# Kernel tuning notes

Measured on AMD Instinct MI355X. Metric: run time of the kernel, lower is better.

The kernel has to match this reference:

```python
"""Hybrid chunk-causal streaming-encoder trunk: 4 interleaved layers.

Layer i uses token mixer (i mod 2): 0 -> gated linear attention (GLA, chunked,
low-rank data-dependent gate), 1 -> DeepSeek-sparse-attention (DSA) style
indexer + top-k gathered MQA/MLA-latent softmax attention with a shared T5
relative-position bias. Every layer: x += mixer(rmsnorm(x)); x += swiglu(rmsnorm(x)).
A final RMSNorm is applied at the end.

Input x: (BATCH, SEQ, D_MODEL) float32. Output: (BATCH, SEQ, D_MODEL).
Chunk-causal: frame t reads every frame of its own CHUNK-sized chunk and all
earlier frames.
"""
import math
import jax, jax.numpy as jnp
from jax import lax

D_MODEL = 2048
BATCH = 4
SEQ = 4096
DEPTH = 4

CHUNK = 64
N_MIXERS = 2
RMS_EPS = 1e-6

GLA_HEADS = 4
GLA_QK = D_MODEL // 2
GLA_V = D_MODEL
GLA_DK = GLA_QK // GLA_HEADS
GLA_DV = GLA_V // GLA_HEADS
GLA_GATE_RANK = 16
GLA_GATE_TAU = 16.0
GLA_IN = 2 * GLA_QK + 2 * GLA_V + GLA_GATE_RANK

DSA_HEADS = 16
DSA_LATENT = 256
DSA_DV = D_MODEL // DSA_HEADS
IDX_HEADS = 16
IDX_DIM = 128
TOPK_MAX = 256
Q_BLOCK = 128
DSA_IN = DSA_HEADS * DSA_LATENT + DSA_LATENT + IDX_HEADS * IDX_DIM + IDX_DIM + IDX_HEADS

REL_BUCKETS = 32
REL_MAX_DIST = 128

D_FF = -(-8 * D_MODEL // (3 * 256)) * 256

N_GLA = (DEPTH + 1) // 2
N_DSA = DEPTH // 2


def rmsnorm(x, g):
    xf = x.astype(jnp.float32)
    y = xf * lax.rsqrt(jnp.mean(xf * xf, axis=-1, keepdims=True) + RMS_EPS)
    return (y * g.astype(jnp.float32)).astype(x.dtype)


def t5_bucket(rel):
    """T5 bidirectional log-spaced bucket of rel = key_pos - query_pos (int32)."""
    nb = REL_BUCKETS // 2
    max_exact = nb // 2
    ret = (rel > 0).astype(jnp.int32) * nb
    n = jnp.abs(rel)
    large = max_exact + (jnp.log(jnp.maximum(n, 1).astype(jnp.float32) / max_exact)
                         / math.log(REL_MAX_DIST / max_exact) * (nb - max_exact)).astype(jnp.int32)
    large = jnp.minimum(large, nb - 1)
    return ret + jnp.where(n < max_exact, n, large)


def gla_mixer(h, w_in, w_a2, b_a, g_norm, w_out):
    """Chunk-causal GLA: every frame of chunk c reads the gated state S after chunk c."""
    B, T, _ = h.shape
    proj = h @ w_in
    q, k, v, g, a = jnp.split(proj, [GLA_QK, 2 * GLA_QK, 2 * GLA_QK + GLA_V, 2 * GLA_QK + 2 * GLA_V], axis=-1)
    q = q.reshape(B, T, GLA_HEADS, GLA_DK) * (GLA_DK ** -0.5)
    k = k.reshape(B, T, GLA_HEADS, GLA_DK)
    v = v.reshape(B, T, GLA_HEADS, GLA_DV)
    log_alpha = jax.nn.log_sigmoid((a @ w_a2 + b_a).astype(jnp.float32)) / GLA_GATE_TAU
    log_alpha = log_alpha.reshape(B, T, GLA_HEADS, GLA_DK)
    nc = T // CHUNK

    def to_chunks(z):
        return jnp.moveaxis(z.reshape(B, nc, CHUNK, *z.shape[2:]), 1, 0)

    def step(state, xs):
        qc, kc, vc, lac = xs
        lcum = jnp.cumsum(lac, axis=1)
        ltot = lcum[:, -1]
        kd = kc.astype(jnp.float32) * jnp.exp(ltot[:, None] - lcum)
        state = state * jnp.exp(ltot)[..., None] + jnp.einsum('bchk,bchv->bhkv', kd, vc.astype(jnp.float32))
        oc = jnp.einsum('bchk,bhkv->bchv', qc.astype(jnp.float32), state)
        return state, oc

    s0 = jnp.zeros((B, GLA_HEADS, GLA_DK, GLA_DV), jnp.float32)
    _, o = lax.scan(step, s0, (to_chunks(q), to_chunks(k), to_chunks(v), to_chunks(log_alpha)))
    o = jnp.moveaxis(o, 0, 1).reshape(B, T, GLA_HEADS, GLA_DV)
    o = rmsnorm(o, g_norm).reshape(B, T, GLA_V).astype(h.dtype)
    o = o * jax.nn.silu(g)
    return o @ w_out


def dsa_mixer(h, w_in, kv_norm, kidx_norm, w_uv, w_out, rel_bias):
    """Indexer-selected top-k sparse attention over a shared key/value latent."""
    B, T, _ = h.shape
    proj = h @ w_in
    s1 = DSA_HEADS * DSA_LATENT
    s2 = s1 + DSA_LATENT
    s3 = s2 + IDX_HEADS * IDX_DIM
    s4 = s3 + IDX_DIM
    q, c, qi, ki, wi = jnp.split(proj, [s1, s2, s3, s4], axis=-1)
    q = q.reshape(B, T, DSA_HEADS, DSA_LATENT)
    c = rmsnorm(c, kv_norm)
    qi = qi.reshape(B, T, IDX_HEADS, IDX_DIM)
    ki = rmsnorm(ki, kidx_norm).astype(jnp.float32)
    wi = wi * (IDX_HEADS ** -0.5)
    k_sel = min(TOPK_MAX, T // 4)
    pos = jnp.arange(T, dtype=jnp.int32)
    key_chunk = pos // CHUNK
    nb = T // Q_BLOCK
    c32 = c.astype(jnp.float32)
    w_uv32 = w_uv.astype(jnp.float32)

    def blk(z):
        return jnp.moveaxis(z.reshape(B, nb, Q_BLOCK, *z.shape[2:]), 1, 0)

    def attend(xs):
        qb, qib, wib, tq = xs
        sc = jax.nn.relu(jnp.einsum('bqhd,bsd->bqhs', qib.astype(jnp.float32), ki) * (IDX_DIM ** -0.5))
        score = jnp.einsum('bqhs,bqh->bqs', sc, wib.astype(jnp.float32))
        q_chunk = tq // CHUNK
        adm = key_chunk[None, :] <= q_chunk[:, None]
        score = jnp.where(adm[None], score, -jnp.inf)
        _, idx = lax.top_k(score, k_sel)
        c_sel = jax.vmap(lambda cb, ib: cb[ib])(c32, idx)
        logits = jnp.einsum('bqhd,bqkd->bqhk', qb.astype(jnp.float32), c_sel) * (DSA_LATENT ** -0.5)
        bias = rel_bias.astype(jnp.float32)[t5_bucket(idx - tq[None, :, None])]
        logits = logits + jnp.swapaxes(bias, -1, -2)
        valid = (idx // CHUNK) <= q_chunk[None, :, None]
        logits = jnp.where(valid[:, :, None, :], logits, -jnp.inf)
        p = jax.nn.softmax(logits, axis=-1)
        ob = jnp.einsum('bqhk,bqkd->bqhd', p, c_sel)
        return jnp.einsum('bqhd,hde->bqhe', ob, w_uv32)

    o = lax.map(attend, (blk(q), blk(qi), blk(wi), pos.reshape(nb, Q_BLOCK)))
    o = jnp.moveaxis(o, 0, 1).reshape(B, T, DSA_HEADS * DSA_DV).astype(h.dtype)
    return o @ w_out


def swiglu(h, w1, w3, w2):
    return (jax.nn.silu(h @ w1) * (h @ w3)) @ w2


def setup_inputs(seed: int = 0) -> dict:
    key = jax.random.key(seed)
    ks = jax.random.split(key, 24)
    f32 = jnp.float32

    def nrm(k, shape, scale):
        return jax.random.normal(k, shape, f32) * scale

    out_scale = (2.0 * DEPTH) ** -0.5
    return {
        "x": nrm(ks[0], (BATCH, SEQ, D_MODEL), 1.0),
        "norm_mix": 1.0 + nrm(ks[1], (DEPTH, D_MODEL), 0.05),
        "norm_ffn": 1.0 + nrm(ks[2], (DEPTH, D_MODEL), 0.05),
        "norm_final": 1.0 + nrm(ks[3], (D_MODEL,), 0.05),
        "gla_w_in": nrm(ks[4], (N_GLA, D_MODEL, GLA_IN), D_MODEL ** -0.5),
        "gla_w_a2": nrm(ks[5], (N_GLA, GLA_GATE_RANK, GLA_QK), GLA_GATE_RANK ** -0.5),
        "gla_b_a": nrm(ks[6], (N_GLA, GLA_QK), 0.1),
        "gla_g_norm": 1.0 + nrm(ks[7], (N_GLA, GLA_DV), 0.05),
        "gla_w_out": nrm(ks[8], (N_GLA, GLA_V, D_MODEL), GLA_V ** -0.5 * out_scale),
        "dsa_w_in": nrm(ks[9], (N_DSA, D_MODEL, DSA_IN), D_MODEL ** -0.5),
        "dsa_kv_norm": 1.0 + nrm(ks[10], (N_DSA, DSA_LATENT), 0.05),
        "dsa_kidx_norm": 1.0 + nrm(ks[11], (N_DSA, IDX_DIM), 0.05),
        "dsa_w_uv": nrm(ks[12], (N_DSA, DSA_HEADS, DSA_LATENT, DSA_DV), DSA_LATENT ** -0.5),
        "dsa_w_out": nrm(ks[13], (N_DSA, DSA_HEADS * DSA_DV, D_MODEL), (DSA_HEADS * DSA_DV) ** -0.5 * out_scale),
        "rel_bias": nrm(ks[14], (REL_BUCKETS, DSA_HEADS), 0.5),
        "ffn_w1": nrm(ks[15], (DEPTH, D_MODEL, D_FF), D_MODEL ** -0.5),
        "ffn_w3": nrm(ks[16], (DEPTH, D_MODEL, D_FF), D_MODEL ** -0.5),
        "ffn_w2": nrm(ks[17], (DEPTH, D_FF, D_MODEL), D_FF ** -0.5 * out_scale),
    }


def reference(x, norm_mix, norm_ffn, norm_final,
              gla_w_in, gla_w_a2, gla_b_a, gla_g_norm, gla_w_out,
              dsa_w_in, dsa_kv_norm, dsa_kidx_norm, dsa_w_uv, dsa_w_out,
              rel_bias, ffn_w1, ffn_w3, ffn_w2):
    for i in range(DEPTH):
        h = rmsnorm(x, norm_mix[i])
        j = i // N_MIXERS
        if i % N_MIXERS == 0:
            y = gla_mixer(h, gla_w_in[j], gla_w_a2[j], gla_b_a[j], gla_g_norm[j], gla_w_out[j])
        else:
            y = dsa_mixer(h, dsa_w_in[j], dsa_kv_norm[j], dsa_kidx_norm[j], dsa_w_uv[j], dsa_w_out[j], rel_bias)
        x = x + y
        x = x + swiglu(rmsnorm(x, norm_ffn[i]), ffn_w1[i], ffn_w3[i], ffn_w2[i])
    return rmsnorm(x, norm_final)
```

## Files before the change

kernel.hip:

```cpp
#include <hip/hip_runtime.h>
#include <hip/hip_cooperative_groups.h>
#include <cstdio>
#include <cstdint>
namespace cg = cooperative_groups;

#ifndef PH_MASK
#define PH_MASK 0xFFFF
#endif
#define PHON(k) ((PH_MASK >> (k)) & 1)
#ifndef REP_MASK
#define REP_MASK 0
#endif
#ifndef MK_MULTI
#define MK_MULTI 0
#endif

#define LAS __attribute__((address_space(3)))
typedef unsigned short bf16_t;
typedef short bf16x8 __attribute__((ext_vector_type(8)));
typedef short s16x4 __attribute__((ext_vector_type(4)));
typedef float f32x4 __attribute__((ext_vector_type(4)));
typedef float f32x16 __attribute__((ext_vector_type(16)));
typedef unsigned u32x4 __attribute__((ext_vector_type(4)));
typedef unsigned u32x2 __attribute__((ext_vector_type(2)));
// ... 1 lines not shown

constexpr int NB = 4, T = 4096, M = NB * T, D = 2048, FF = 5632;
constexpr int P1_LD = 4352, P1_Q = 0, P1_K = 1024, P1_G = 2048, P1_A = 4096;
constexpr int P2_LD = 6656, P2_Q = 0, P2_C = 4096, P2_QI = 4352, P2_KI = 6400, P2_WI = 6528;
constexpr float RMS_EPS = 1e-6f;

constexpr size_t MiB = 1u << 20;
constexpr size_t WS_W = 1 * MiB;
constexpr size_t GLA_STRIDE = 33 * MiB, GLA_WINA = 0, GLA_WV = 17 * MiB, GLA_WOUT = 25 * MiB;
constexpr size_t DSA_BASE = WS_W + 66 * MiB, DSA_STRIDE = 36 * MiB, DSA_WIN = 0, DSA_WUV = 26 * MiB, DSA_WOUT = 28 * MiB;
constexpr size_t FFN_BASE = WS_W + 138 * MiB, FFN_STRIDE = 66 * MiB, FFN_W13 = 0, FFN_W2 = 44 * MiB;
constexpr size_t WS_H = 403 * MiB, WS_P = 467 * MiB, WS_VT = 603 * MiB, WS_X2 = 675 * MiB;
constexpr size_t WS_KDT = WS_X2, WS_DEC = WS_X2 + 32 * MiB, WS_O = WS_X2 + 33 * MiB;
constexpr size_t WS_CN = WS_X2, WS_KI = WS_X2 + 8 * MiB, WS_WI = WS_X2 + 12 * MiB, WS_IDX = WS_X2 + 13 * MiB, WS_OB = WS_X2 + 29 * MiB;
constexpr size_t WS_XR = 832 * MiB;
constexpr size_t WS_END = 896 * MiB;
constexpr int LDS_BYTES = 163840, LDS_CTL = 163584;

struct Params { const float* in[18]; float* out; unsigned char* ws; int ph_lo, ph_hi; };
struct Ctx { int tid, lane, wave, bid, G; unsigned char* ws; };

__device__ __forceinline__ float bf2f(bf16_t u) { return __builtin_bit_cast(float, (unsigned)u << 16); }
__device__ __forceinline__ float bflo(unsigned u) { return __builtin_bit_cast(float, u << 16); }
__device__ __forceinline__ float bfhi(unsigned u) { return __builtin_bit_cast(float, u & 0xffff0000u); }
typedef __bf16 bf16x2_t __attribute__((ext_vector_type(2)));
typedef float f32x2_t __attribute__((ext_vector_type(2)));
__device__ __forceinline__ unsigned pk2(float lo, float hi) { const f32x2_t v = {lo, hi}; const bf16x2_t b = __builtin_convertvector(v, bf16x2_t); return __builtin_bit_cast(unsigned, b); }
__device__ __forceinline__ float wave_sum(float v) {
#pragma unroll
    for (int o = 1; o < 64; o <<= 1) v += __shfl_xor(v, o);
    return v;
// ... 10 lines not shown
struct Unit { int pm, pn; };
struct Gemm { const bf16_t* A; const bf16_t* Bt; int M, N, K, lda, ldb, apn; };

struct StaticOrder {
    int nM, nN, nwg, G, c;
    __device__ void init(int M_, int N_, int G_, int c_) { nM = M_ / BM; nN = N_ / BM; nwg = nM * nN; G = G_; c = c_; }
    __device__ bool next(int i, Unit& u) const {
        const long L = (long)i * G + c; if (L >= nwg) return false;
        int wgid = (int)L; { const int q = nwg / NXCD, r = nwg % NXCD, xcd = wgid % NXCD, off = wgid / NXCD; wgid = (xcd < r ? xcd * (q + 1) : r * (q + 1) + (xcd - r) * q) + off; }
        const int nig = WGM * nN, gid = wgid / nig, fm = gid * WGM, gsz = (nM - fm) < WGM ? (nM - fm) : WGM;
        u.pm = fm + ((wgid % nig) % gsz); u.pn = (wgid % nig) / gsz; return true;
    }
};

struct EpiStore {
    bf16_t* O; int ldc;
    __device__ __forceinline__ void operator()(const f32x4 (&acc)[2][2][4][2], const Unit& u, int wr, int wc, int fr, int fq) const {
        const int row0 = u.pm * BM + wr * 64 + fr, col0 = u.pn * BM + wc * 32 + 8 * fq;
#pragma unroll
        for (int ai = 0; ai < 2; ++ai)
#pragma unroll
            for (int m = 0; m < 4; ++m) { bf16_t* rowp = O + (size_t)(row0 + ai * HALF + m * 16) * ldc + col0;
#pragma unroll
                for (int bj = 0; bj < 2; ++bj) { const f32x4 v0 = acc[ai][bj][m][0], v1 = acc[ai][bj][m][1];
                    u32x4 w; w.x = pk2(v0[0], v0[1]); w.y = pk2(v0[2], v0[3]); w.z = pk2(v1[0], v1[1]); w.w = pk2(v1[2], v1[3]);
                    *(u32x4*)(rowp + bj * HALF) = w; } }
    }
};
struct EpiResid {
    const float* xin_f; bf16_t* xr;
    __device__ __forceinline__ void operator()(const f32x4 (&acc)[2][2][4][2], const Unit& u, int wr, int wc, int fr, int fq) const {
        const int row0 = u.pm * BM + wr * 64 + fr, col0 = u.pn * BM + wc * 32 + 8 * fq;
#pragma unroll
        for (int ai = 0; ai < 2; ++ai)
#pragma unroll
            for (int m = 0; m < 4; ++m) { const size_t ro = (size_t)(row0 + ai * HALF + m * 16) * D + col0;
#pragma unroll
                for (int bj = 0; bj < 2; ++bj) { f32x4 a0, a1;
                    if (xin_f) { a0 = *(const f32x4*)(xin_f + ro + bj * HALF); a1 = *(const f32x4*)(xin_f + ro + bj * HALF + 4); }
                    else { const u32x4 xv = *(const u32x4*)(xr + ro + bj * HALF); a0 = (f32x4){bflo(xv.x), bfhi(xv.x), bflo(xv.y), bfhi(xv.y)}; a1 = (f32x4){bflo(xv.z), bfhi(xv.z), bflo(xv.w), bfhi(xv.w)}; }
                    const f32x4 o0 = a0 + acc[ai][bj][m][0], o1 = a1 + acc[ai][bj][m][1];
                    u32x4 w; w.x = pk2(o0[0], o0[1]); w.y = pk2(o0[2], o0[3]); w.z = pk2(o1[0], o1[1]); w.w = pk2(o1[2], o1[3]);
                    *(u32x4*)(xr + ro + bj * HALF) = w; } }
    }
};
struct EpiSwiglu {
    bf16_t* U;
    __device__ __forceinline__ void operator()(const f32x4 (&acc)[2][2][4][2], const Unit& u, int wr, int wc, int fr, int fq) const {
        const int row0 = u.pm * BM + wr * 64 + fr, col0 = u.pn * 128 + wc * 16 + 4 * fq;
#pragma unroll
        for (int ai = 0; ai < 2; ++ai)
#pragma unroll
            for (int m = 0; m < 4; ++m) { bf16_t* rowp = U + (size_t)(row0 + ai * HALF + m * 16) * FF + col0;
#pragma unroll
                for (int bj = 0; bj < 2; ++bj) { const f32x4 g = acc[ai][bj][m][0], v = acc[ai][bj][m][1]; float o[4];
#pragma unroll
                    for (int i = 0; i < 4; ++i) { const float e = __builtin_amdgcn_exp2f(-1.44269504089f * g[i]); o[i] = g[i] * __builtin_amdgcn_rcpf(1.0f + e) * v[i]; }
                    u32x2 w; w.x = pk2(o[0], o[1]); w.y = pk2(o[2], o[3]);
                    *(u32x2*)(rowp + bj * 64) = w; } }
    }
};

template <class Epi, class Sched>
__device__ __forceinline__ void gemm_phase(LAS unsigned char* lds, const Gemm g, const Sched& S, const Epi& E, const int tid) {
    const int wid = __builtin_amdgcn_readfirstlane(tid >> 6), lane = tid & 63, wr = wid >> 2, wc = wid & 3, fr = lane & 15, fq = lane >> 4;
    const int K = g.K, nt = K / BK;
    unsigned voffA[2], voffB[2];
#pragma unroll
    for (int i = 0; i < 2; ++i) { int R, C; stage_rc(tid * 16 + i * 8192, R, C); const int Rb = (R & ~31) + perm32(R & 31);
        voffA[i] = (unsigned)(R * g.lda + C) * 2u; voffB[i] = (unsigned)(Rb * g.ldb + C) * 2u; }
// ... 66 lines not shown
    PG8_WAIT_V(0);
    PG8_BAR;
#undef PG8_SA
#undef PG8_SB
#undef PG8_STAGE
#undef PG8_LDA
#undef PG8_LDB
#undef PG8_MMA
#undef PG8_WAIT_V
#undef PG8_WAIT_L
#undef PG8_BAR
#undef PG8_SCHED
}
}

struct TrSeg { const float* W; int ldw, ncols, K; bf16_t* WT; int ldt, row_off, mode; };
__device__ __forceinline__ void tr_item(const TrSeg& s, int kb, int nb, LAS float* scr, int lane) {
    const int k0 = 64 * kb, n0 = 64 * nb;
    const int c4 = (lane & 15) * 4, kq = lane >> 4;
    const bool okc = (n0 + c4) < s.ncols;
    const float* src = s.W + (size_t)(k0 + kq) * s.ldw + n0 + c4;
    f32x4 v[16];
#pragma unroll
    for (int i = 0; i < 16; ++i) v[i] = okc ? *(const f32x4*)(src + (size_t)(4 * i) * s.ldw) : (f32x4){0.f, 0.f, 0.f, 0.f};
#pragma unroll
    for (int i = 0; i < 16; ++i) { LAS float* d = scr + (4 * i + kq) * 65 + c4; d[0] = v[i][0]; d[1] = v[i][1]; d[2] = v[i][2]; d[3] = v[i][3]; }
    asm volatile("s_waitcnt lgkmcnt(0)" ::: "memory");
    const int c = lane & 7;
#pragma unroll
    for (int j = 0; j < 8; ++j) { const int n = (lane >> 3) + 8 * j, gn = n0 + n; const LAS float* sp = scr + (8 * c) * 65 + n;
        u32x4 o; o.x = pk2(sp[0 * 65], sp[1 * 65]); o.y = pk2(sp[2 * 65], sp[3 * 65]); o.z = pk2(sp[4 * 65], sp[5 * 65]); o.w = pk2(sp[6 * 65], sp[7 * 65]);
        const int row = s.mode ? (8 * (gn >> 2) + (gn & 3) + s.row_off) : (s.row_off + gn);
        if (gn < s.ncols) *(u32x4*)(s.WT + (size_t)row * s.ldt + k0 + 8 * c) = o; }
    asm volatile("s_waitcnt lgkmcnt(0)" ::: "memory");
}
__device__ __forceinline__ void tr_run(const TrSeg& s, int& next, int& base, int NGW, LAS float* scr, int lane) {
    const int nnb = (s.ncols + 63) >> 6, n = (s.K >> 6) * nnb;
    while (next < base + n) { const int it = next - base; tr_item(s, it / nnb, it % nnb, scr, lane); next += NGW; }
    base += n;
}
__device__ __forceinline__ void prologue_phase(const Params& p, const Ctx& cx, LAS unsigned char* lds) {
    const int wave = cx.wave, lane = cx.lane, G = cx.G, gw = cx.bid * 8 + wave, NGW = G * 8;
    LAS float* scr = (LAS float*)(lds + wave * 16640);
    unsigned char* ws = cx.ws;
    int next = gw, base = 0;
    for (int j = 0; j < 2; ++j) {
        const float* w_in = p.in[4] + (size_t)j * D * 6160;
        bf16_t* WinA = (bf16_t*)(ws + WS_W + j * GLA_STRIDE + GLA_WINA); bf16_t* Wv = (bf16_t*)(ws + WS_W + j * GLA_STRIDE + GLA_WV); bf16_t* Wo = (bf16_t*)(ws + WS_W + j * GLA_STRIDE + GLA_WOUT);
        { TrSeg s{w_in, 6160, 2048, D, WinA, D, 0, 0}; tr_run(s, next, base, NGW, scr, lane); }
        { TrSeg s{w_in + 2048, 6160, 2048, D, Wv, D, 0, 0}; tr_run(s, next, base, NGW, scr, lane); }
        { TrSeg s{w_in + 4096, 6160, 2048, D, WinA, D, 2048, 0}; tr_run(s, next, base, NGW, scr, lane); }
        { TrSeg s{w_in + 6144, 6160, 16, D, WinA, D, 4096, 0}; tr_run(s, next, base, NGW, scr, lane); }
        { TrSeg s{p.in[8] + (size_t)j * D * D, D, D, D, Wo, D, 0, 0}; tr_run(s, next, base, NGW, scr, lane); }
    }
    for (int j = 0; j < 2; ++j) {
        bf16_t* Win = (bf16_t*)(ws + DSA_BASE + j * DSA_STRIDE + DSA_WIN); bf16_t* Wuv = (bf16_t*)(ws + DSA_BASE + j * DSA_STRIDE + DSA_WUV); bf16_t* Wo = (bf16_t*)(ws + DSA_BASE + j * DSA_STRIDE + DSA_WOUT);
        { TrSeg s{p.in[9] + (size_t)j * D * 6544, 6544, 6544, D, Win, D, 0, 0}; tr_run(s, next, base, NGW, scr, lane); }
        for (int h = 0; h < 16; ++h) {
            TrSeg s{p.in[12] + (size_t)(j * 16 + h) * 256 * 128, 128, 128, 256, Wuv + (size_t)((h >> 1) * 256 + (h & 1) * 128) * 512 + (h & 1) * 256, 512, 0, 0};
            tr_run(s, next, base, NGW, scr, lane);
        }
        { TrSeg s{p.in[13] + (size_t)j * D * D, D, D, D, Wo, D, 0, 0}; tr_run(s, next, base, NGW, scr, lane); }
        for (int i = cx.bid * 512 + cx.tid; i < 65536; i += G * 512) {
            const int blk = i >> 12, r = (i >> 5) & 127, ch = i & 31, pn = blk >> 1, hh = blk & 1;
            *(u32x4*)(Wuv + (size_t)(pn * 256 + hh * 128 + r) * 512 + (1 - hh) * 256 + ch * 8) = (u32x4){0u, 0u, 0u, 0u};
        }
    }
    for (int i = 0; i < 4; ++i) {
        bf16_t* W13 = (bf16_t*)(ws + FFN_BASE + i * FFN_STRIDE + FFN_W13); bf16_t* W2 = (bf16_t*)(ws + FFN_BASE + i * FFN_STRIDE + FFN_W2);
        { TrSeg s{p.in[15] + (size_t)i * D * FF, FF, FF, D, W13, D, 0, 1}; tr_run(s, next, base, NGW, scr, lane); }
        { TrSeg s{p.in[16] + (size_t)i * D * FF, FF, FF, D, W13, D, 4, 1}; tr_run(s, next, base, NGW, scr, lane); }
        { TrSeg s{p.in[17] + (size_t)i * FF * D, D, D, FF, W2, FF, 0, 0}; tr_run(s, next, base, NGW, scr, lane); }
    }
}

template <bool BF16IN, bool F32OUT>
__device__ __forceinline__ void rms_phase(const void* xp, const float* g, void* outp, const Ctx& cx) {
    const int lane = cx.lane, gw = cx.bid * 8 + cx.wave, NGW = cx.G * 8;
    f32x4 gv[8], nx[8];
#pragma unroll
    for (int j = 0; j < 8; ++j) gv[j] = ((const f32x4*)g)[lane + 64 * j];
#define RMS_LOAD(ROW) do { if (BF16IN) { const u32x2* xr_ = (const u32x2*)((const bf16_t*)xp + (size_t)(ROW) * D) + lane; \
            _Pragma("unroll") for (int j = 0; j < 8; ++j) { const u32x2 t_ = xr_[64 * j]; nx[j] = (f32x4){bflo(t_.x), bfhi(t_.x), bflo(t_.y), bfhi(t_.y)}; } } \
        else { const f32x4* xr_ = (const f32x4*)((const float*)xp + (size_t)(ROW) * D) + lane; _Pragma("unroll") for (int j = 0; j < 8; ++j) nx[j] = xr_[64 * j]; } } while (0)
    if (gw < M) RMS_LOAD(gw);
    for (int m = gw; m < M; m += NGW) {
        f32x4 v[8]; float s = 0.f;
// ... 1 lines not shown
        for (int j = 0; j < 8; ++j) v[j] = nx[j];
        if (m + NGW < M) RMS_LOAD(m + NGW);
#pragma unroll
        for (int j = 0; j < 8; ++j) s += (v[j][0] * v[j][0] + v[j][1] * v[j][1]) + (v[j][2] * v[j][2] + v[j][3] * v[j][3]);
        s = wave_sum(s);
        const float r = 1.0f / sqrtf(s * (1.0f / D) + RMS_EPS);
        if (F32OUT) { f32x4* o = (f32x4*)((float*)outp + (size_t)m * D) + lane;
#pragma unroll
            for (int j = 0; j < 8; ++j) o[64 * j] = v[j] * r * gv[j];
        } else { u32x2* o = (u32x2*)((bf16_t*)outp + (size_t)m * D) + lane;
#pragma unroll
            for (int j = 0; j < 8; ++j) { const f32x4 y = v[j] * r * gv[j]; u32x2 w; w.x = pk2(y[0], y[1]); w.y = pk2(y[2], y[3]); o[64 * j] = w; } }
    }
#undef RMS_LOAD
}
__device__ __forceinline__ float fexp(float x) { return __builtin_amdgcn_exp2f(x * 1.44269504089f); }
__device__ __forceinline__ float log_sigmoid(float z) { return fminf(z, 0.f) - __builtin_amdgcn_logf(1.0f + fexp(-fabsf(z))) * 0.69314718056f; }
__device__ __forceinline__ void gla_gate_phase(const Params& p, const Ctx& cx, int j, LAS unsigned char* lds) {
    const bf16_t* P1 = (const bf16_t*)(cx.ws + WS_P); bf16_t* KDT = (bf16_t*)(cx.ws + WS_KDT); float* DEC = (float*)(cx.ws + WS_DEC);
    const bf16_t* H = (const bf16_t*)(cx.ws + WS_H); const bf16_t* Wa = (const bf16_t*)(cx.ws + WS_W + (size_t)j * GLA_STRIDE + GLA_WINA) + (size_t)4096 * D;
    const float* w_a2 = p.in[5] + (size_t)j * 16 * 1024; const float* b_a = p.in[6] + (size_t)j * 1024;
    const int wave = cx.wave, lane = cx.lane, fr = lane & 15, fq = lane >> 4;
    LAS float* al = (LAS float*)(lds + 32768);
    for (int it = cx.bid; it < 512; it += cx.G) {
        const int bc = it >> 1, kcol = (it & 1) * 512 + cx.tid, b = bc >> 6, c = bc & 63, tok0 = b * T + c * 64;
        __syncthreads();
        {
            f32x4 acc[4];
#pragma unroll
            for (int tt = 0; tt < 4; ++tt) acc[tt] = (f32x4){0.f, 0.f, 0.f, 0.f};
            const bf16_t* hp = H + (size_t)(tok0 + fr) * D + 256 * wave + 8 * fq;
            const bf16_t* wp = Wa + (size_t)fr * D + 256 * wave + 8 * fq;
#pragma unroll
            for (int ss = 0; ss < 8; ++ss) { const bf16x8 bfg = *(const bf16x8*)(wp + 32 * ss);
#pragma unroll
                for (int tt = 0; tt < 4; ++tt) { const bf16x8 afg = *(const bf16x8*)(hp + (size_t)(16 * tt) * D + 32 * ss); acc[tt] = mfma16(afg, bfg, acc[tt]); } }
#pragma unroll
            for (int tt = 0; tt < 4; ++tt) *(LAS f32x4*)(lds + ((wave * 4 + tt) * 64 + lane) * 16) = acc[tt];
        }
        __syncthreads();
        if (cx.tid < 256) { const int tt = cx.tid >> 6, l2 = cx.tid & 63;
            f32x4 v = *(const LAS f32x4*)(lds + (tt * 64 + l2) * 16);
#pragma unroll
            for (int w8 = 1; w8 < 8; ++w8) v = v + *(const LAS f32x4*)(lds + ((w8 * 4 + tt) * 64 + l2) * 16);
            const int tokl = 16 * tt + 4 * (l2 >> 4), r = l2 & 15;
#pragma unroll
            for (int i = 0; i < 4; ++i) al[(tokl + i) * 16 + r] = v[i]; }
        __syncthreads();
        float w[16];
#pragma unroll
        for (int r = 0; r < 16; ++r) w[r] = w_a2[r * 1024 + kcol];
        const float bias = b_a[kcol];
        float cum = 0.f;
        for (int t = 0; t < 64; ++t) {
            const LAS f32x4* ap = (const LAS f32x4*)(al + t * 16); const f32x4 a0 = ap[0], a1 = ap[1], a2 = ap[2], a3 = ap[3];
            float z = bias;
#pragma unroll
            for (int r = 0; r < 4; ++r) { z += a0[r] * w[r] + a1[r] * w[4 + r]; z += a2[r] * w[8 + r] + a3[r] * w[12 + r]; }
            cum += log_sigmoid(z) * (1.0f / 16.0f);
        }
        const float ltot = cum; cum = 0.f;
        for (int t8 = 0; t8 < 8; ++t8) {
            float kd[8];
#pragma unroll
            for (int e = 0; e < 8; ++e) {
                const int t = 8 * t8 + e;
                const LAS f32x4* ap = (const LAS f32x4*)(al + t * 16); const f32x4 a0 = ap[0], a1 = ap[1], a2 = ap[2], a3 = ap[3];
                float z = bias;
#pragma unroll
                for (int r = 0; r < 4; ++r) { z += a0[r] * w[r] + a1[r] * w[4 + r]; z += a2[r] * w[8 + r] + a3[r] * w[12 + r]; }
                cum += log_sigmoid(z) * (1.0f / 16.0f);
                kd[e] = bf2f(P1[(size_t)(tok0 + t) * P1_LD + P1_K + kcol]) * fexp(ltot - cum);
            }
            u32x4 o; o.x = pk2(kd[0], kd[1]); o.y = pk2(kd[2], kd[3]); o.z = pk2(kd[4], kd[5]); o.w = pk2(kd[6], kd[7]);
            *(u32x4*)(KDT + (size_t)kcol * M + tok0 + 8 * t8) = o;
        }
        DEC[(size_t)bc * 1024 + kcol] = fexp(ltot);
    }
}

constexpr int SC_KDB = 144, SC_QB = 528, SC_KD_BYTES = 256 * SC_KDB, SC_DEC_OFF = SC_KD_BYTES + 64 * SC_QB, SC_BUF = SC_DEC_OFF + 1024, SC_PART = SC_BUF;
__device__ __forceinline__ void gla_scan_phase(const Params& p, const Ctx& cx, LAS unsigned char* lds) {
    const bf16_t* P1 = (const bf16_t*)(cx.ws + WS_P); const bf16_t* VT = (const bf16_t*)(cx.ws + WS_VT); const bf16_t* KDT = (const bf16_t*)(cx.ws + WS_KDT);
    const float* DEC = (const float*)(cx.ws + WS_DEC); bf16_t* O = (bf16_t*)(cx.ws + WS_O);
    const int tid = cx.tid, wave = cx.wave, lane = cx.lane, G = cx.G, fr = lane & 15, fq = lane >> 4;
    const int vt = wave & 1, kq = wave >> 1;
    for (int item = cx.bid; item < 256; item += G) {
// ... 358 lines not shown
            if (og + 1u == (tg + 1u) * nx) xb_add(&bar[XB_TOPGEN], 1u);
            else XB_SPIN(xb_ld(&bar[XB_TOPGEN]) == tg, bar);
            __builtin_amdgcn_fence(__ATOMIC_ACQUIRE, "agent");
            xb_add(&bar[XB_XGEN(b.x)], 1u);
            asm volatile("s_waitcnt vmcnt(0)" ::: "memory");
        } else {
            XB_SPIN(xb_ld(&bar[XB_XGEN(b.x)]) == gen, bar);
            __builtin_amdgcn_fence(__ATOMIC_ACQUIRE, "agent");
            asm volatile("s_waitcnt vmcnt(0)" ::: "memory");
        }
    }
    __syncthreads();
}

constexpr int N_PHASES = 42;
__host__ __device__ inline bool phase_is_nop(int ph) { if (ph == 0 || ph == 41) return false; const int L = (ph - 1) / 10, s = (ph - 1) % 10; return (!(L & 1)) && s == 6; }

__host__ __device__ inline int phase_kind(int ph) {
    if (ph == 0) return 0; if (ph == 41) return 1;
    const int L = (ph - 1) / 10, s = (ph - 1) % 10; const bool gla = !(L & 1);
    if (s == 0 || s == 7) return 1; if (s == 1 || (!gla && s == 5)) return 2; if ((gla && s == 5) || (!gla && s == 6) || s == 9) return 3; if (s == 8) return 4;
    if (gla) return 3 + s; return 6 + s;
}
__global__ void __launch_bounds__(512, 2) trunk_fwd(Params p) {
    extern __shared__ __attribute__((aligned(16))) unsigned char smem[];
    LAS unsigned char* lds = (LAS unsigned char*)smem;
    volatile LAS unsigned* bst = (volatile LAS unsigned*)(lds + LDS_CTL);
    if (threadIdx.x < 64) bst[threadIdx.x] = 0u;
    __syncthreads();
    XcdBarrier gbar = xcd_barrier_post((unsigned*)p.ws, bst);
    if (p.ph_lo > 1000) cg::this_grid().sync();
    for (int ph = p.ph_lo, rep_ = 0; ph < p.ph_hi;) {
        if (phase_is_nop(ph)) { ++ph; continue; }
        Ctx cx;
        { int t_ = threadIdx.x; asm volatile("" : "+v"(t_)); int b_ = blockIdx.x; asm volatile("" : "+s"(b_)); int g_ = gridDim.x; asm volatile("" : "+s"(g_));
          size_t z_ = 0; asm volatile("" : "+s"(z_)); unsigned char* w_ = p.ws + z_;
          cx.tid = t_; cx.lane = t_ & 63; cx.wave = __builtin_amdgcn_readfirstlane(t_ >> 6); cx.bid = b_; cx.G = g_; cx.ws = w_; }
        unsigned char* ws = cx.ws;
        bf16_t* Hb = (bf16_t*)(ws + WS_H); bf16_t* Pb = (bf16_t*)(ws + WS_P);
        if (ph == 0) { if (PHON(0)) prologue_phase(p, cx, lds); }
        else if (ph == 41) { if (PHON(1)) rms_phase<true, true>(ws + WS_XR, p.in[3], p.out, cx); }
        else {
            const int L = (ph - 1) / 10, s = (ph - 1) % 10, j = L >> 1; const bool gla = !(L & 1);
            unsigned char* wg = ws + WS_W + j * GLA_STRIDE; unsigned char* wd = ws + DSA_BASE + j * DSA_STRIDE; unsigned char* wf = ws + FFN_BASE + L * FFN_STRIDE;
            if (s == 0) { if (PHON(1)) { if (L == 0) rms_phase<false, false>(p.in[0], p.in[1], Hb, cx); else rms_phase<true, false>(ws + WS_XR, p.in[1] + (size_t)L * D, Hb, cx); } }
            else if (s == 7) { if (PHON(1)) rms_phase<true, false>(ws + WS_XR, p.in[2] + (size_t)L * D, Hb, cx); }
            else if (s == 1 || (!gla && s == 5)) {
                const int ng = (gla && s == 1) ? 2 : 1;
                for (int gi = 0; gi < ng; ++gi) {
                    pg8::Gemm g; pg8::EpiStore E;
                    if (gla) {
                        if (gi == 0) { g = pg8::Gemm{Hb, (const bf16_t*)(wg + GLA_WINA), M, 4096, D, D, D, 0}; E = pg8::EpiStore{Pb, P1_LD}; }
                        else { g = pg8::Gemm{(const bf16_t*)(wg + GLA_WV), Hb, D, M, D, D, D, 0}; E = pg8::EpiStore{(bf16_t*)(ws + WS_VT), M}; }
                    } else if (s == 1) { g = pg8::Gemm{Hb, (const bf16_t*)(wd + DSA_WIN), M, P2_LD, D, D, D, 0}; E = pg8::EpiStore{Pb, P2_LD}; }
                    else { g = pg8::Gemm{(const bf16_t*)(ws + WS_OB), (const bf16_t*)(wd + DSA_WUV), M, D, 512, 4096, 512, 512}; E = pg8::EpiStore{Hb, D}; }
                    pg8::StaticOrder S; S.init(g.M, g.N, cx.G, cx.bid);
                    if (PHON(2)) pg8::gemm_phase(lds, g, S, E, cx.tid);
                }
            } else if ((gla && s == 5) || (!gla && s == 6) || s == 9) {
                pg8::Gemm g;
                if (s == 9) g = pg8::Gemm{Pb, (const bf16_t*)(wf + FFN_W2), M, D, FF, FF, FF, 0};
                else g = pg8::Gemm{Hb, (const bf16_t*)(gla ? wg + GLA_WOUT : wd + DSA_WOUT), M, D, D, D, D, 0};
                pg8::EpiResid E{(L == 0 && s < 6) ? p.in[0] : nullptr, (bf16_t*)(ws + WS_XR)};
                pg8::StaticOrder S; S.init(g.M, g.N, cx.G, cx.bid);
                if (PHON(3)) pg8::gemm_phase(lds, g, S, E, cx.tid);
            } else if (s == 8) {
                pg8::Gemm g{Hb, (const bf16_t*)(wf + FFN_W13), M, 2 * FF, D, D, D, 0};
                pg8::EpiSwiglu E{Pb};
                pg8::StaticOrder S; S.init(g.M, g.N, cx.G, cx.bid);
                if (PHON(4)) pg8::gemm_phase(lds, g, S, E, cx.tid);
            } else if (gla) {
                if (s == 2) { if (PHON(5)) gla_gate_phase(p, cx, j, lds); }
                else if (s == 3) { if (PHON(6)) gla_scan_phase(p, cx, lds); }
                else if (s == 4) { if (PHON(7)) gla_normgate_phase(p, cx, j); }
            } else {
                if (s == 2) { if (PHON(8)) dsa_post_phase(p, cx, j); }
                else if (s == 3) { if (PHON(9)) dsa_index_phase(p, cx, lds); }
                else if (s == 4) { if (PHON(10)) dsa_attn_phase(p, cx, lds); }
            }
        }
        if (ph + 1 < p.ph_hi) { xcd_barrier(gbar); if ((REP_MASK >> 11) & 1) xcd_barrier(gbar); }
        if (REP_MASK && rep_ == 0 && phase_kind(ph) != 3 && ((REP_MASK >> phase_kind(ph)) & 1)) rep_ = 1; else { rep_ = 0; ++ph; }
    }
}

extern "C" void kernel_launch(void* const* d_in, const int* in_sizes, int n_in, void* d_out, int out_size, void* d_ws, size_t ws_size, hipStream_t stream) {
    static int grid = 0;
    if (!grid) {
        if (n_in != 18 || out_size != M * D || ws_size < WS_END) { fprintf(stderr, "kernel_launch: unexpected shapes (n_in %d out %d ws %zu)\n", n_in, out_size, ws_size); grid = -1; return; }
        int dev = 0, cus = 0, per_cu = 0;
        hipGetDevice(&dev); hipDeviceGetAttribute(&cus, hipDeviceAttributeMultiprocessorCount, dev);
        if (hipFuncSetAttribute((const void*)trunk_fwd, hipFuncAttributeMaxDynamicSharedMemorySize, LDS_BYTES) != hipSuccess) { fprintf(stderr, "kernel_launch: hipFuncSetAttribute failed\n"); grid = -1; return; }
        hipOccupancyMaxActiveBlocksPerMultiprocessor(&per_cu, (const void*)trunk_fwd, 512, LDS_BYTES);
// ... 23 lines not shown
```

Before: 8.265 ms.

## Fold RMSNorm gains into weights and apply row rstd in GEMM epilogues

RMSNorm gains are multiplied into the transposed projection and FFN weights during the prologue. The per-row inverse RMS is built from partial sums of squares that the residual GEMM epilogue writes, and it is applied as a row scale in the consuming GEMM epilogues. The residual stream is fed straight in as the A operand, so the normalized H buffer is no longer materialized and a full rmsnorm pass per sublayer becomes a small rstd reduction. Layer 0's input is converted to bf16 and its rstd is computed in the prologue. In exchange, the GEMM A operand is the unnormalized bf16 residual, which changes rounding behaviour, and the epilogues do extra reductions and stores.

```diff
diff --git a/kernel.hip b/kernel.hip
--- a/kernel.hip
+++ b/kernel.hip
@@ -39,7 +39,8 @@
 constexpr size_t WS_KDT = WS_X2, WS_DEC = WS_X2 + 32 * MiB, WS_O = WS_X2 + 33 * MiB;
 constexpr size_t WS_CN = WS_X2, WS_KI = WS_X2 + 8 * MiB, WS_WI = WS_X2 + 12 * MiB, WS_IDX = WS_X2 + 13 * MiB, WS_OB = WS_X2 + 29 * MiB;
 constexpr size_t WS_XR = 832 * MiB;
-constexpr size_t WS_END = 896 * MiB;
+constexpr size_t WS_RSTD = 896 * MiB, WS_SS = 897 * MiB;
+constexpr size_t WS_END = 900 * MiB;
 constexpr int LDS_BYTES = 163840, LDS_CTL = 163584;
 
 struct Params { const float* in[18]; float* out; unsigned char* ws; int ph_lo, ph_hi; };
@@ -80,46 +81,58 @@
 };
 
 struct EpiStore {
-    bf16_t* O; int ldc;
+    bf16_t* O; int ldc; const float* rstd;
     __device__ __forceinline__ void operator()(const f32x4 (&acc)[2][2][4][2], const Unit& u, int wr, int wc, int fr, int fq) const {
         const int row0 = u.pm * BM + wr * 64 + fr, col0 = u.pn * BM + wc * 32 + 8 * fq;
+        float rs[2][4];
 #pragma unroll
         for (int ai = 0; ai < 2; ++ai)
 #pragma unroll
+            for (int m = 0; m < 4; ++m) rs[ai][m] = rstd ? rstd[row0 + ai * HALF + m * 16] : 1.0f;
+#pragma unroll
+        for (int ai = 0; ai < 2; ++ai)
+#pragma unroll
             for (int m = 0; m < 4; ++m) { bf16_t* rowp = O + (size_t)(row0 + ai * HALF + m * 16) * ldc + col0;
 #pragma unroll
-                for (int bj = 0; bj < 2; ++bj) { const f32x4 v0 = acc[ai][bj][m][0], v1 = acc[ai][bj][m][1];
+                for (int bj = 0; bj < 2; ++bj) { const f32x4 v0 = acc[ai][bj][m][0] * rs[ai][m], v1 = acc[ai][bj][m][1] * rs[ai][m];
                     u32x4 w; w.x = pk2(v0[0], v0[1]); w.y = pk2(v0[2], v0[3]); w.z = pk2(v1[0], v1[1]); w.w = pk2(v1[2], v1[3]);
                     *(u32x4*)(rowp + bj * HALF) = w; } }
     }
 };
 struct EpiResid {
-    const float* xin_f; bf16_t* xr;
+    bf16_t* xr; float* ss;
     __device__ __forceinline__ void operator()(const f32x4 (&acc)[2][2][4][2], const Unit& u, int wr, int wc, int fr, int fq) const {
         const int row0 = u.pm * BM + wr * 64 + fr, col0 = u.pn * BM + wc * 32 + 8 * fq;
 #pragma unroll
         for (int ai = 0; ai < 2; ++ai)
 #pragma unroll
-            for (int m = 0; m < 4; ++m) { const size_t ro = (size_t)(row0 + ai * HALF + m * 16) * D + col0;
-#pragma unroll
-                for (int bj = 0; bj < 2; ++bj) { f32x4 a0, a1;
-                    if (xin_f) { a0 = *(const f32x4*)(xin_f + ro + bj * HALF); a1 = *(const f32x4*)(xin_f + ro + bj * HALF + 4); }
-                    else { const u32x4 xv = *(const u32x4*)(xr + ro + bj * HALF); a0 = (f32x4){bflo(xv.x), bfhi(xv.x), bflo(xv.y), bfhi(xv.y)}; a1 = (f32x4){bflo(xv.z), bfhi(xv.z), bflo(xv.w), bfhi(xv.w)}; }
+            for (int m = 0; m < 4; ++m) { const int row = row0 + ai * HALF + m * 16; const size_t ro = (size_t)row * D + col0; float sq = 0.f;
+#pragma unroll
+                for (int bj = 0; bj < 2; ++bj) { const u32x4 xv = *(const u32x4*)(xr + ro + bj * HALF);
+                    const f32x4 a0 = (f32x4){bflo(xv.x), bfhi(xv.x), bflo(xv.y), bfhi(xv.y)}, a1 = (f32x4){bflo(xv.z), bfhi(xv.z), bflo(xv.w), bfhi(xv.w)};
                     const f32x4 o0 = a0 + acc[ai][bj][m][0], o1 = a1 + acc[ai][bj][m][1];
                     u32x4 w; w.x = pk2(o0[0], o0[1]); w.y = pk2(o0[2], o0[3]); w.z = pk2(o1[0], o1[1]); w.w = pk2(o1[2], o1[3]);
-                    *(u32x4*)(xr + ro + bj * HALF) = w; } }
+                    *(u32x4*)(xr + ro + bj * HALF) = w;
+                    sq += ((o0[0] * o0[0] + o0[1] * o0[1]) + (o0[2] * o0[2] + o0[3] * o0[3])) + ((o1[0] * o1[0] + o1[1] * o1[1]) + (o1[2] * o1[2] + o1[3] * o1[3])); }
+                sq += __shfl_xor(sq, 16); sq += __shfl_xor(sq, 32);
+                if (fq == 0) ss[(size_t)row * 32 + u.pn * 4 + wc] = sq; }
     }
 };
 struct EpiSwiglu {
-    bf16_t* U;
+    bf16_t* U; const float* rstd;
     __device__ __forceinline__ void operator()(const f32x4 (&acc)[2][2][4][2], const Unit& u, int wr, int wc, int fr, int fq) const {
         const int row0 = u.pm * BM + wr * 64 + fr, col0 = u.pn * 128 + wc * 16 + 4 * fq;
+        float rs[2][4];
 #pragma unroll
         for (int ai = 0; ai < 2; ++ai)
 #pragma unroll
+            for (int m = 0; m < 4; ++m) rs[ai][m] = rstd[row0 + ai * HALF + m * 16];
+#pragma unroll
+        for (int ai = 0; ai < 2; ++ai)
+#pragma unroll
             for (int m = 0; m < 4; ++m) { bf16_t* rowp = U + (size_t)(row0 + ai * HALF + m * 16) * FF + col0;
 #pragma unroll
-                for (int bj = 0; bj < 2; ++bj) { const f32x4 g = acc[ai][bj][m][0], v = acc[ai][bj][m][1]; float o[4];
+                for (int bj = 0; bj < 2; ++bj) { const f32x4 g = acc[ai][bj][m][0] * rs[ai][m], v = acc[ai][bj][m][1] * rs[ai][m]; float o[4];
 #pragma unroll
                     for (int i = 0; i < 4; ++i) { const float e = __builtin_amdgcn_exp2f(-1.44269504089f * g[i]); o[i] = g[i] * __builtin_amdgcn_rcpf(1.0f + e) * v[i]; }
                     u32x2 w; w.x = pk2(o[0], o[1]); w.y = pk2(o[2], o[3]);
@@ -216,7 +229,7 @@
 }
 }
 
-struct TrSeg { const float* W; int ldw, ncols, K; bf16_t* WT; int ldt, row_off, mode; };
+struct TrSeg { const float* W; int ldw, ncols, K; bf16_t* WT; int ldt, row_off, mode; const float* gain; };
 __device__ __forceinline__ void tr_item(const TrSeg& s, int kb, int nb, LAS float* scr, int lane) {
     const int k0 = 64 * kb, n0 = 64 * nb;
     const int c4 = (lane & 15) * 4, kq = lane >> 4;
@@ -225,6 +238,9 @@
     f32x4 v[16];
 #pragma unroll
     for (int i = 0; i < 16; ++i) v[i] = okc ? *(const f32x4*)(src + (size_t)(4 * i) * s.ldw) : (f32x4){0.f, 0.f, 0.f, 0.f};
+    if (s.gain) {
+#pragma unroll
+        for (int i = 0; i < 16; ++i) v[i] = v[i] * s.gain[k0 + 4 * i + kq]; }
 #pragma unroll
     for (int i = 0; i < 16; ++i) { LAS float* d = scr + (4 * i + kq) * 65 + c4; d[0] = v[i][0]; d[1] = v[i][1]; d[2] = v[i][2]; d[3] = v[i][3]; }
     asm volatile("s_waitcnt lgkmcnt(0)" ::: "memory");
@@ -248,21 +264,22 @@
     int next = gw, base = 0;
     for (int j = 0; j < 2; ++j) {
         const float* w_in = p.in[4] + (size_t)j * D * 6160;
+        const float* gmix = p.in[1] + (size_t)(2 * j) * D;
         bf16_t* WinA = (bf16_t*)(ws + WS_W + j * GLA_STRIDE + GLA_WINA); bf16_t* Wv = (bf16_t*)(ws + WS_W + j * GLA_STRIDE + GLA_WV); bf16_t* Wo = (bf16_t*)(ws + WS_W + j * GLA_STRIDE + GLA_WOUT);
-        { TrSeg s{w_in, 6160, 2048, D, WinA, D, 0, 0}; tr_run(s, next, base, NGW, scr, lane); }
-        { TrSeg s{w_in + 2048, 6160, 2048, D, Wv, D, 0, 0}; tr_run(s, next, base, NGW, scr, lane); }
-        { TrSeg s{w_in + 4096, 6160, 2048, D, WinA, D, 2048, 0}; tr_run(s, next, base, NGW, scr, lane); }
-        { TrSeg s{w_in + 6144, 6160, 16, D, WinA, D, 4096, 0}; tr_run(s, next, base, NGW, scr, lane); }
-        { TrSeg s{p.in[8] + (size_t)j * D * D, D, D, D, Wo, D, 0, 0}; tr_run(s, next, base, NGW, scr, lane); }
+        { TrSeg s{w_in, 6160, 2048, D, WinA, D, 0, 0, gmix}; tr_run(s, next, base, NGW, scr, lane); }
+        { TrSeg s{w_in + 2048, 6160, 2048, D, Wv, D, 0, 0, gmix}; tr_run(s, next, base, NGW, scr, lane); }
+        { TrSeg s{w_in + 4096, 6160, 2048, D, WinA, D, 2048, 0, gmix}; tr_run(s, next, base, NGW, scr, lane); }
+        { TrSeg s{w_in + 6144, 6160, 16, D, WinA, D, 4096, 0, gmix}; tr_run(s, next, base, NGW, scr, lane); }
+        { TrSeg s{p.in[8] + (size_t)j * D * D, D, D, D, Wo, D, 0, 0, nullptr}; tr_run(s, next, base, NGW, scr, lane); }
     }
     for (int j = 0; j < 2; ++j) {
         bf16_t* Win = (bf16_t*)(ws + DSA_BASE + j * DSA_STRIDE + DSA_WIN); bf16_t* Wuv = (bf16_t*)(ws + DSA_BASE + j * DSA_STRIDE + DSA_WUV); bf16_t* Wo = (bf16_t*)(ws + DSA_BASE + j * DSA_STRIDE + DSA_WOUT);
-        { TrSeg s{p.in[9] + (size_t)j * D * 6544, 6544, 6544, D, Win, D, 0, 0}; tr_run(s, next, base, NGW, scr, lane); }
+        { TrSeg s{p.in[9] + (size_t)j * D * 6544, 6544, 6544, D, Win, D, 0, 0, p.in[1] + (size_t)(2 * j + 1) * D}; tr_run(s, next, base, NGW, scr, lane); }
         for (int h = 0; h < 16; ++h) {
-            TrSeg s{p.in[12] + (size_t)(j * 16 + h) * 256 * 128, 128, 128, 256, Wuv + (size_t)((h >> 1) * 256 + (h & 1) * 128) * 512 + (h & 1) * 256, 512, 0, 0};
+            TrSeg s{p.in[12] + (size_t)(j * 16 + h) * 256 * 128, 128, 128, 256, Wuv + (size_t)((h >> 1) * 256 + (h & 1) * 128) * 512 + (h & 1) * 256, 512, 0, 0, nullptr};
             tr_run(s, next, base, NGW, scr, lane);
         }
-        { TrSeg s{p.in[13] + (size_t)j * D * D, D, D, D, Wo, D, 0, 0}; tr_run(s, next, base, NGW, scr, lane); }
+        { TrSeg s{p.in[13] + (size_t)j * D * D, D, D, D, Wo, D, 0, 0, nullptr}; tr_run(s, next, base, NGW, scr, lane); }
         for (int i = cx.bid * 512 + cx.tid; i < 65536; i += G * 512) {
             const int blk = i >> 12, r = (i >> 5) & 127, ch = i & 31, pn = blk >> 1, hh = blk & 1;
             *(u32x4*)(Wuv + (size_t)(pn * 256 + hh * 128 + r) * 512 + (1 - hh) * 256 + ch * 8) = (u32x4){0u, 0u, 0u, 0u};
@@ -270,9 +287,17 @@
     }
     for (int i = 0; i < 4; ++i) {
         bf16_t* W13 = (bf16_t*)(ws + FFN_BASE + i * FFN_STRIDE + FFN_W13); bf16_t* W2 = (bf16_t*)(ws + FFN_BASE + i * FFN_STRIDE + FFN_W2);
-        { TrSeg s{p.in[15] + (size_t)i * D * FF, FF, FF, D, W13, D, 0, 1}; tr_run(s, next, base, NGW, scr, lane); }
-        { TrSeg s{p.in[16] + (size_t)i * D * FF, FF, FF, D, W13, D, 4, 1}; tr_run(s, next, base, NGW, scr, lane); }
-        { TrSeg s{p.in[17] + (size_t)i * FF * D, D, D, FF, W2, FF, 0, 0}; tr_run(s, next, base, NGW, scr, lane); }
+        { TrSeg s{p.in[15] + (size_t)i * D * FF, FF, FF, D, W13, D, 0, 1, p.in[2] + (size_t)i * D}; tr_run(s, next, base, NGW, scr, lane); }
+        { TrSeg s{p.in[16] + (size_t)i * D * FF, FF, FF, D, W13, D, 4, 1, p.in[2] + (size_t)i * D}; tr_run(s, next, base, NGW, scr, lane); }
+        { TrSeg s{p.in[17] + (size_t)i * FF * D, D, D, FF, W2, FF, 0, 0, nullptr}; tr_run(s, next, base, NGW, scr, lane); }
+    }
+    bf16_t* XR = (bf16_t*)(ws + WS_XR); float* RS = (float*)(ws + WS_RSTD);
+    for (int m = gw; m < M; m += NGW) {
+        const f32x4* xr = (const f32x4*)(p.in[0] + (size_t)m * D) + lane; u32x2* o = (u32x2*)(XR + (size_t)m * D) + lane; float sq = 0.f;
+#pragma unroll
+        for (int jq = 0; jq < 8; ++jq) { const f32x4 v = xr[64 * jq]; sq += (v[0] * v[0] + v[1] * v[1]) + (v[2] * v[2] + v[3] * v[3]); u32x2 w; w.x = pk2(v[0], v[1]); w.y = pk2(v[2], v[3]); o[64 * jq] = w; }
+        sq = wave_sum(sq);
+        if (lane == 0) RS[m] = 1.0f / sqrtf(sq * (1.0f / D) + RMS_EPS);
     }
 }
 
@@ -304,11 +329,20 @@
     }
 #undef RMS_LOAD
 }
+__device__ __forceinline__ void rstd_phase(const Ctx& cx) {
+    const float* SS = (const float*)(cx.ws + WS_SS); float* RS = (float*)(cx.ws + WS_RSTD);
+    for (int m = cx.bid * 512 + cx.tid; m < M; m += cx.G * 512) {
+        const f32x4* sp = (const f32x4*)(SS + (size_t)m * 32); float t = 0.f;
+#pragma unroll
+        for (int q = 0; q < 8; ++q) { const f32x4 a = sp[q]; t += (a[0] + a[1]) + (a[2] + a[3]); }
+        RS[m] = 1.0f / sqrtf(t * (1.0f / D) + RMS_EPS);
+    }
+}
 __device__ __forceinline__ float fexp(float x) { return __builtin_amdgcn_exp2f(x * 1.44269504089f); }
 __device__ __forceinline__ float log_sigmoid(float z) { return fminf(z, 0.f) - __builtin_amdgcn_logf(1.0f + fexp(-fabsf(z))) * 0.69314718056f; }
 __device__ __forceinline__ void gla_gate_phase(const Params& p, const Ctx& cx, int j, LAS unsigned char* lds) {
     const bf16_t* P1 = (const bf16_t*)(cx.ws + WS_P); bf16_t* KDT = (bf16_t*)(cx.ws + WS_KDT); float* DEC = (float*)(cx.ws + WS_DEC);
-    const bf16_t* H = (const bf16_t*)(cx.ws + WS_H); const bf16_t* Wa = (const bf16_t*)(cx.ws + WS_W + (size_t)j * GLA_STRIDE + GLA_WINA) + (size_t)4096 * D;
+    const bf16_t* H = (const bf16_t*)(cx.ws + WS_XR); const float* RS = (const float*)(cx.ws + WS_RSTD); const bf16_t* Wa = (const bf16_t*)(cx.ws + WS_W + (size_t)j * GLA_STRIDE + GLA_WINA) + (size_t)4096 * D;
     const float* w_a2 = p.in[5] + (size_t)j * 16 * 1024; const float* b_a = p.in[6] + (size_t)j * 1024;
     const int wave = cx.wave, lane = cx.lane, fr = lane & 15, fq = lane >> 4;
     LAS float* al = (LAS float*)(lds + 32768);
@@ -334,8 +368,9 @@
 #pragma unroll
             for (int w8 = 1; w8 < 8; ++w8) v = v + *(const LAS f32x4*)(lds + ((w8 * 4 + tt) * 64 + l2) * 16);
             const int tokl = 16 * tt + 4 * (l2 >> 4), r = l2 & 15;
-#pragma unroll
-            for (int i = 0; i < 4; ++i) al[(tokl + i) * 16 + r] = v[i]; }
+            const f32x4 rq = *(const f32x4*)(RS + tok0 + tokl);
+#pragma unroll
+            for (int i = 0; i < 4; ++i) al[(tokl + i) * 16 + r] = v[i] * rq[i]; }
         __syncthreads();
         float w[16];
 #pragma unroll
@@ -360,7 +395,7 @@
 #pragma unroll
                 for (int r = 0; r < 4; ++r) { z += a0[r] * w[r] + a1[r] * w[4 + r]; z += a2[r] * w[8 + r] + a3[r] * w[12 + r]; }
                 cum += log_sigmoid(z) * (1.0f / 16.0f);
-                kd[e] = bf2f(P1[(size_t)(tok0 + t) * P1_LD + P1_K + kcol]) * fexp(ltot - cum);
+                kd[e] = bf2f(P1[(size_t)(tok0 + t) * P1_LD + P1_K + kcol]) * fexp(ltot - cum) * RS[tok0 + t];
             }
             u32x4 o; o.x = pk2(kd[0], kd[1]); o.y = pk2(kd[2], kd[3]); o.z = pk2(kd[4], kd[5]); o.w = pk2(kd[6], kd[7]);
             *(u32x4*)(KDT + (size_t)kcol * M + tok0 + 8 * t8) = o;
@@ -749,7 +784,7 @@
 }
 
 constexpr int N_PHASES = 42;
-__host__ __device__ inline bool phase_is_nop(int ph) { if (ph == 0 || ph == 41) return false; const int L = (ph - 1) / 10, s = (ph - 1) % 10; return (!(L & 1)) && s == 6; }
+__host__ __device__ inline bool phase_is_nop(int ph) { if (ph == 0 || ph == 41) return false; const int L = (ph - 1) / 10, s = (ph - 1) % 10; return (L == 0 && s == 0) || ((!(L & 1)) && s == 6); }
 
 __host__ __device__ inline int phase_kind(int ph) {
     if (ph == 0) return 0; if (ph == 41) return 1;
@@ -767,51 +802,49 @@
     if (p.ph_lo > 1000) cg::this_grid().sync();
     for (int ph = p.ph_lo, rep_ = 0; ph < p.ph_hi;) {
         if (phase_is_nop(ph)) { ++ph; continue; }
-        Ctx cx;
-        { int t_ = threadIdx.x; asm volatile("" : "+v"(t_)); int b_ = blockIdx.x; asm volatile("" : "+s"(b_)); int g_ = gridDim.x; asm volatile("" : "+s"(g_));
-          size_t z_ = 0; asm volatile("" : "+s"(z_)); unsigned char* w_ = p.ws + z_;
-          cx.tid = t_; cx.lane = t_ & 63; cx.wave = __builtin_amdgcn_readfirstlane(t_ >> 6); cx.bid = b_; cx.G = g_; cx.ws = w_; }
-        unsigned char* ws = cx.ws;
-        bf16_t* Hb = (bf16_t*)(ws + WS_H); bf16_t* Pb = (bf16_t*)(ws + WS_P);
-        if (ph == 0) { if (PHON(0)) prologue_phase(p, cx, lds); }
-        else if (ph == 41) { if (PHON(1)) rms_phase<true, true>(ws + WS_XR, p.in[3], p.out, cx); }
+        int b_ = blockIdx.x; asm volatile("" : "+s"(b_)); int g_ = gridDim.x; asm volatile("" : "+s"(g_));
+        size_t z_ = 0; asm volatile("" : "+s"(z_)); unsigned char* ws = p.ws + z_;
+#define MKCX Ctx cx; { int t_ = threadIdx.x; asm volatile("" : "+v"(t_)); cx.tid = t_; cx.lane = t_ & 63; cx.wave = __builtin_amdgcn_readfirstlane(t_ >> 6); cx.bid = b_; cx.G = g_; cx.ws = ws; }
+        bf16_t* Hb = (bf16_t*)(ws + WS_H); bf16_t* Pb = (bf16_t*)(ws + WS_P); bf16_t* XRp = (bf16_t*)(ws + WS_XR); const float* RSk = (const float*)(ws + WS_RSTD);
+        if (ph == 0) { if (PHON(0)) { MKCX; prologue_phase(p, cx, lds); } }
+        else if (ph == 41) { if (PHON(1)) { MKCX; rms_phase<true, true>(ws + WS_XR, p.in[3], p.out, cx); } }
         else {
             const int L = (ph - 1) / 10, s = (ph - 1) % 10, j = L >> 1; const bool gla = !(L & 1);
             unsigned char* wg = ws + WS_W + j * GLA_STRIDE; unsigned char* wd = ws + DSA_BASE + j * DSA_STRIDE; unsigned char* wf = ws + FFN_BASE + L * FFN_STRIDE;
-            if (s == 0) { if (PHON(1)) { if (L == 0) rms_phase<false, false>(p.in[0], p.in[1], Hb, cx); else rms_phase<true, false>(ws + WS_XR, p.in[1] + (size_t)L * D, Hb, cx); } }
-            else if (s == 7) { if (PHON(1)) rms_phase<true, false>(ws + WS_XR, p.in[2] + (size_t)L * D, Hb, cx); }
+            if (s == 0) { if (PHON(1)) { MKCX; rstd_phase(cx); } }
+            else if (s == 7) { if (PHON(1)) { MKCX; rstd_phase(cx); } }
             else if (s == 1 || (!gla && s == 5)) {
                 const int ng = (gla && s == 1) ? 2 : 1;
                 for (int gi = 0; gi < ng; ++gi) {
                     pg8::Gemm g; pg8::EpiStore E;
                     if (gla) {
-                        if (gi == 0) { g = pg8::Gemm{Hb, (const bf16_t*)(wg + GLA_WINA), M, 4096, D, D, D, 0}; E = pg8::EpiStore{Pb, P1_LD}; }
-                        else { g = pg8::Gemm{(const bf16_t*)(wg + GLA_WV), Hb, D, M, D, D, D, 0}; E = pg8::EpiStore{(bf16_t*)(ws + WS_VT), M}; }
-                    } else if (s == 1) { g = pg8::Gemm{Hb, (const bf16_t*)(wd + DSA_WIN), M, P2_LD, D, D, D, 0}; E = pg8::EpiStore{Pb, P2_LD}; }
-                    else { g = pg8::Gemm{(const bf16_t*)(ws + WS_OB), (const bf16_t*)(wd + DSA_WUV), M, D, 512, 4096, 512, 512}; E = pg8::EpiStore{Hb, D}; }
-                    pg8::StaticOrder S; S.init(g.M, g.N, cx.G, cx.bid);
-                    if (PHON(2)) pg8::gemm_phase(lds, g, S, E, cx.tid);
+                        if (gi == 0) { g = pg8::Gemm{XRp, (const bf16_t*)(wg + GLA_WINA), M, 4096, D, D, D, 0}; E = pg8::EpiStore{Pb, P1_LD, RSk}; }
+                        else { g = pg8::Gemm{(const bf16_t*)(wg + GLA_WV), XRp, D, M, D, D, D, 0}; E = pg8::EpiStore{(bf16_t*)(ws + WS_VT), M, nullptr}; }
+                    } else if (s == 1) { g = pg8::Gemm{XRp, (const bf16_t*)(wd + DSA_WIN), M, P2_LD, D, D, D, 0}; E = pg8::EpiStore{Pb, P2_LD, RSk}; }
+                    else { g = pg8::Gemm{(const bf16_t*)(ws + WS_OB), (const bf16_t*)(wd + DSA_WUV), M, D, 512, 4096, 512, 512}; E = pg8::EpiStore{Hb, D, nullptr}; }
+                    pg8::StaticOrder S; S.init(g.M, g.N, g_, b_); int t2_ = threadIdx.x; asm volatile("" : "+v"(t2_));
+                    if (PHON(2)) pg8::gemm_phase(lds, g, S, E, t2_);
                 }
             } else if ((gla && s == 5) || (!gla && s == 6) || s == 9) {
                 pg8::Gemm g;
                 if (s == 9) g = pg8::Gemm{Pb, (const bf16_t*)(wf + FFN_W2), M, D, FF, FF, FF, 0};
                 else g = pg8::Gemm{Hb, (const bf16_t*)(gla ? wg + GLA_WOUT : wd + DSA_WOUT), M, D, D, D, D, 0};
-                pg8::EpiResid E{(L == 0 && s < 6) ? p.in[0] : nullptr, (bf16_t*)(ws + WS_XR)};
-                pg8::StaticOrder S; S.init(g.M, g.N, cx.G, cx.bid);
-                if (PHON(3)) pg8::gemm_phase(lds, g, S, E, cx.tid);
+                pg8::EpiResid E{XRp, (float*)(ws + WS_SS)};
+                pg8::StaticOrder S; S.init(g.M, g.N, g_, b_); int t2_ = threadIdx.x; asm volatile("" : "+v"(t2_));
+                if (PHON(3)) pg8::gemm_phase(lds, g, S, E, t2_);
             } else if (s == 8) {
-                pg8::Gemm g{Hb, (const bf16_t*)(wf + FFN_W13), M, 2 * FF, D, D, D, 0};
-                pg8::EpiSwiglu E{Pb};
-                pg8::StaticOrder S; S.init(g.M, g.N, cx.G, cx.bid);
-                if (PHON(4)) pg8::gemm_phase(lds, g, S, E, cx.tid);
+                pg8::Gemm g{XRp, (const bf16_t*)(wf + FFN_W13), M, 2 * FF, D, D, D, 0};
+                pg8::EpiSwiglu E{Pb, RSk};
+                pg8::StaticOrder S; S.init(g.M, g.N, g_, b_); int t2_ = threadIdx.x; asm volatile("" : "+v"(t2_));
+                if (PHON(4)) pg8::gemm_phase(lds, g, S, E, t2_);
             } else if (gla) {
-                if (s == 2) { if (PHON(5)) gla_gate_phase(p, cx, j, lds); }
-                else if (s == 3) { if (PHON(6)) gla_scan_phase(p, cx, lds); }
-                else if (s == 4) { if (PHON(7)) gla_normgate_phase(p, cx, j); }
+                if (s == 2) { if (PHON(5)) { MKCX; gla_gate_phase(p, cx, j, lds); } }
+                else if (s == 3) { if (PHON(6)) { MKCX; gla_scan_phase(p, cx, lds); } }
+                else if (s == 4) { if (PHON(7)) { MKCX; gla_normgate_phase(p, cx, j); } }
             } else {
-                if (s == 2) { if (PHON(8)) dsa_post_phase(p, cx, j); }
-                else if (s == 3) { if (PHON(9)) dsa_index_phase(p, cx, lds); }
-                else if (s == 4) { if (PHON(10)) dsa_attn_phase(p, cx, lds); }
+                if (s == 2) { if (PHON(8)) { MKCX; dsa_post_phase(p, cx, j); } }
+                else if (s == 3) { if (PHON(9)) { MKCX; dsa_index_phase(p, cx, lds); } }
+                else if (s == 4) { if (PHON(10)) { MKCX; dsa_attn_phase(p, cx, lds); } }
             }
         }
         if (ph + 1 < p.ph_hi) { xcd_barrier(gbar); if ((REP_MASK >> 11) & 1) xcd_barrier(gbar); }
```

Result: no change. 8.131 ms (-1.6%).
